# Kernel tuning notes

Hardware: AMD Instinct MI355X
Metric: run time of the kernel (lower is better)

Reference implementation:

```python
import jax, jax.numpy as jnp
from jax import lax
import numpy as np

D_MODEL = 1024
BATCH = 1
SEQ = 16384
DEPTH = 4
DEC_BATCH = 32
DEC_SEQ = 32
PAST_LEN = 2048

CHUNK = 64
D_FF = 4 * D_MODEL
N_AB_LAYERS = (DEPTH + 1) // 2
N_C_LAYERS = DEPTH // 2
RET_HEADS = 4
RET_DK = D_MODEL // 16
RET_DV = D_MODEL // 8
ROPE_BASE = 10000.0
HG_HEADS = 4
HG_DK = D_MODEL // 8
HG_DV = D_MODEL // 8
AB_IN = 2 * RET_HEADS * RET_DK + 2 * RET_HEADS * RET_DV + 2 * HG_HEADS * HG_DK + 2 * HG_HEADS * HG_DV
AB_OUT = RET_HEADS * RET_DV + HG_HEADS * HG_DV
RW_N = 64
RW_HEADS = D_MODEL // RW_N
RW_DECAY_LORA = 64
RW_AAA_LORA = 64
RW_MV_LORA = 32
RW_GATE_LORA = 160
NORM_EPS = 1e-6
RW_LN_EPS = 64e-5


def _rmsnorm(x, g):
    xf = x.astype(jnp.float32)
    y = xf * lax.rsqrt(jnp.mean(xf * xf, -1, keepdims=True) + NORM_EPS)
    return (y * g.astype(jnp.float32)).astype(x.dtype)


def _head_rms(o):
    return o * lax.rsqrt(jnp.mean(o * o, -1, keepdims=True) + NORM_EPS)


def _rotary(x, pos):
    half = x.shape[-1] // 2
    inv = ROPE_BASE ** (-jnp.arange(half, dtype=jnp.float32) / half)
    ang = pos[:, None] * inv[None, :]
    cos = jnp.cos(ang)[None, :, None, :]
    sin = jnp.sin(ang)[None, :, None, :]
    x1, x2 = x[..., :half], x[..., half:]
    return jnp.concatenate([x1 * cos - x2 * sin, x1 * sin + x2 * cos], -1)


def _chunked_scan(step, s0, *seqs):
    b, t = seqs[0].shape[:2]
    l = min(t, CHUNK)
    n = t // l
    blocks = tuple(jnp.moveaxis(a.reshape((b, n, l) + a.shape[2:]), 1, 0) for a in seqs)
    s, out = lax.scan(lambda s, xs: step(s, *xs), s0, blocks)
    out = jnp.moveaxis(out, 0, 1)
    return out.reshape((b, t) + out.shape[3:]), s


def _retention_step(s, q, k, v):
    l = q.shape[1]
    log_g = jnp.log1p(-jnp.exp2(-5.0 - jnp.arange(RET_HEADS, dtype=jnp.float32)))
    idx = jnp.arange(l, dtype=jnp.float32)
    rel = idx[:, None] - idx[None, :]
    dmat = jnp.exp(jnp.where(rel[None] >= 0, rel[None] * log_g[:, None, None], -jnp.inf))
    scores = jnp.einsum('bihd,bjhd->bhij', q, k) * dmat
    inner = jnp.einsum('bhij,bjhe->bihe', scores, v)
    cross = jnp.einsum('bihd,bhde->bihe', q, s) * jnp.exp((idx[:, None] + 1.0) * log_g[None, :])[None, :, :, None]
    k_dec = k * jnp.exp((l - 1.0 - idx)[:, None] * log_g[None, :])[None, :, :, None]
    s_new = jnp.exp(l * log_g)[None, :, None, None] * s + jnp.einsum('bjhd,bjhe->bhde', k_dec, v)
    return s_new, inner + cross


def _hgrn2_step(s, q, k, v, log_f):
    l = q.shape[1]
    b = jnp.cumsum(log_f, axis=1)
    causal = jnp.tril(jnp.ones((l, l), dtype=bool))
    diff = b[:, :, None] - b[:, None, :]
    decay = jnp.exp(jnp.where(causal[None, :, :, None, None], diff, -jnp.inf))
    attn = jnp.einsum('bihc,bjhc,bijhc->bhij', q, k, decay)
    inner = jnp.einsum('bhij,bjhe->bihe', attn, v)
    cross = jnp.einsum('bihc,bhce->bihe', q * jnp.exp(b), s)
    b_last = b[:, -1:]
    s_new = jnp.exp(b_last[:, 0])[..., None] * s + jnp.einsum('bjhc,bjhe->bhce', k * jnp.exp(b_last - b), v)
    return s_new, inner + cross


def _mix_ab(h, pos, s_ret, s_hg, w_in, lb, hg_g, w_out):
    f32 = jnp.float32
    bsz, t, _ = h.shape
    z = (h @ w_in).astype(f32)
    widths = [RET_HEADS * RET_DK] * 2 + [RET_HEADS * RET_DV] * 2 + [HG_HEADS * HG_DK] * 2 + [HG_HEADS * HG_DV] * 2
    cuts = [int(c) for c in np.cumsum(widths)[:-1]]
    q_a, k_a, v_a, g_a, q_b, f_b, i_b, g_b = jnp.split(z, cuts, axis=-1)
    q = _rotary(q_a.reshape(bsz, t, RET_HEADS, RET_DK), pos) * (RET_DK ** -0.5)
    k = _rotary(k_a.reshape(bsz, t, RET_HEADS, RET_DK), pos)
    v = v_a.reshape(bsz, t, RET_HEADS, RET_DV)
    o_a, s_ret = _chunked_scan(_retention_step, s_ret.astype(f32), q, k, v)
    o_a = _head_rms(o_a).reshape(bsz, t, -1) * jax.nn.silu(g_a)
    lb = lb.reshape(HG_HEADS, HG_DK)
    zf = f_b.reshape(bsz, t, HG_HEADS, HG_DK)
    log_f = jnp.logaddexp(jnp.log(lb), jnp.log1p(-lb) + jax.nn.log_sigmoid(zf))
    k_b = (1.0 - lb) * jax.nn.sigmoid(-zf)
    q_h = jax.nn.silu(q_b).reshape(bsz, t, HG_HEADS, HG_DK)
    v_h = i_b.reshape(bsz, t, HG_HEADS, HG_DV)
    o_b, s_hg = _chunked_scan(_hgrn2_step, s_hg.astype(f32), q_h, k_b, v_h, log_f)
    o_b = (_head_rms(o_b) * hg_g.astype(f32)).reshape(bsz, t, -1) * jax.nn.sigmoid(g_b)
    out = jnp.concatenate([o_a, o_b], -1).astype(h.dtype) @ w_out
    return out, s_ret, s_hg


def _mix_rwkv(h, shift, s_wkv, v_first, vres, mu, w_rkv, w0, w1, w2, a0, a1, a2, g1, g2, k_k, k_a, r_k, ln_g, ln_b, w_out):
    f32 = jnp.float32
    bsz, t, d = h.shape
    prev = jnp.concatenate([shift[:, None].astype(h.dtype), h[:, :-1]], axis=1)
    xx = prev - h
    xr, xw, xk, xv, xa, xg = [h + xx * mu[i] for i in range(6)]
    r = (xr @ w_rkv[0]).astype(f32)
    k = (xk @ w_rkv[1]).astype(f32)
    v = (xv @ w_rkv[2]).astype(f32)
    if vres is None:
        v_first = v
    else:
        v0, v1, v2 = vres
        v = v + (v_first - v) * jax.nn.sigmoid((v0 + (xv @ v1) @ v2).astype(f32))
    w = -jax.nn.softplus(-(w0 + jnp.tanh(xw @ w1) @ w2).astype(f32)) - 0.5
    decay = jnp.exp(-jnp.exp(w))
    a = jax.nn.sigmoid((a0 + (xa @ a1) @ a2).astype(f32))
    g = jax.nn.sigmoid(xg @ g1) @ g2
    heads = lambda u: u.reshape(bsz, t, RW_HEADS, RW_N)
    kk = heads(k * k_k)
    kk = kk / jnp.maximum(jnp.sqrt(jnp.sum(kk * kk, -1, keepdims=True)), 1e-12)
    k_h = heads(k * (1.0 + (a - 1.0) * k_a))
    r_h, v_h, w_h, a_h = heads(r), heads(v), heads(decay), heads(a)

    def step(s, inp):
        r_t, w_t, k_t, v_t, kk_t, a_t = inp
        sa = jnp.einsum('bhij,bhj->bhi', s, -kk_t)
        s = s * w_t[:, :, None, :] + sa[..., None] * (kk_t * a_t)[:, :, None, :] + v_t[..., None] * k_t[:, :, None, :]
        return s, jnp.einsum('bhij,bhj->bhi', s, r_t)

    tm = lambda u: jnp.moveaxis(u, 1, 0)
    s_wkv, y = lax.scan(step, s_wkv.astype(f32), tuple(tm(u) for u in (r_h, w_h, k_h, v_h, kk, a_h)))
    y = tm(y)
    mean = jnp.mean(y, -1, keepdims=True)
    var = jnp.mean(jnp.square(y - mean), -1, keepdims=True)
    y = ((y - mean) * lax.rsqrt(var + RW_LN_EPS)).reshape(bsz, t, d) * ln_g + ln_b
    y = y + (jnp.sum(r_h * k_h * r_k, -1, keepdims=True) * v_h).reshape(bsz, t, d)
    out = (y * g).astype(h.dtype) @ w_out
    return out, s_wkv, h[:, -1], v_first


def _trunk(x, c, pos, s_ret, s_hg, s_wkv, s_shift, W):
    lb_all = jnp.cumsum(jax.nn.softmax(W['hg_lb'].astype(jnp.float32), axis=0), axis=0)
    lb_all = lb_all - lb_all[:1]
    cond = jax.nn.silu(c)
    new_ret, new_hg, new_wkv, new_shift = [], [], [], []
    v_first = None
    for layer in range(DEPTH):
        mod = cond @ W['mod_w'][layer] + W['mod_b'][layer]
        sh1, sc1, gt1, sh2, sc2, gt2 = [u[:, None] for u in jnp.split(mod, 6, axis=-1)]
        hmix = _rmsnorm(x, W['norm_mix_g'][layer]) * (1.0 + sc1) + sh1
        m = layer // 2
        if layer % 2 == 0:
            out, r_s, h_s = _mix_ab(hmix, pos, s_ret[m], s_hg[m], W['ab_w_in'][m], lb_all[m], W['hg_norm_g'][m], W['ab_w_out'][m])
            new_ret.append(r_s)
            new_hg.append(h_s)
        else:
            vres = None if m == 0 else (W['rw_v0'][m - 1], W['rw_v1'][m - 1], W['rw_v2'][m - 1])
            out, w_s, sh_s, v_first = _mix_rwkv(hmix, s_shift[m], s_wkv[m], v_first, vres, W['rw_mu'][m], W['rw_w_rkv'][m], W['rw_w0'][m], W['rw_w1'][m], W['rw_w2'][m], W['rw_a0'][m], W['rw_a1'][m], W['rw_a2'][m], W['rw_g1'][m], W['rw_g2'][m], W['rw_k_k'][m], W['rw_k_a'][m], W['rw_r_k'][m], W['rw_ln_g'][m], W['rw_ln_b'][m], W['rw_w_out'][m])
            new_wkv.append(w_s)
            new_shift.append(sh_s)
        x = x + gt1 * out
        hmlp = _rmsnorm(x, W['norm_mlp_g'][layer]) * (1.0 + sc2) + sh2
        x = x + gt2 * (jnp.square(jax.nn.relu(hmlp @ W['mlp_w1'][layer])) @ W['mlp_w2'][layer])
    y = _rmsnorm(x, W['final_g'])
    return (y, jnp.stack(new_ret).astype(s_ret.dtype), jnp.stack(new_hg).astype(s_hg.dtype),
            jnp.stack(new_wkv).astype(s_wkv.dtype), jnp.stack(new_shift).astype(s_shift.dtype))


def setup_inputs(seed: int = 0) -> dict:
    key = jax.random.key(seed)
    ks = iter(jax.random.split(key, 64))
    f32 = jnp.float32

    def nrm(shape, scale):
        return scale * jax.random.normal(next(ks), shape, f32)

    def uni(shape, lo, hi):
        return jax.random.uniform(next(ks), shape, f32, lo, hi)

    d = D_MODEL
    return {
        'x_prompt': nrm((BATCH, SEQ, d), 1.0),
        'x_sample': nrm((DEC_BATCH, DEC_SEQ, d), 1.0),
        'state_ret': nrm((N_AB_LAYERS, DEC_BATCH, RET_HEADS, RET_DK, RET_DV), 0.5),
        'state_hgrn': nrm((N_AB_LAYERS, DEC_BATCH, HG_HEADS, HG_DK, HG_DV), 0.5),
        'state_wkv': nrm((N_C_LAYERS, DEC_BATCH, RW_HEADS, RW_N, RW_N), 0.3),
        'state_shift': nrm((N_C_LAYERS, DEC_BATCH, d), 1.0),
        'c_prompt': nrm((BATCH, d), 1.0),
        'c_sample': nrm((DEC_BATCH, d), 1.0),
        'mod_w': nrm((DEPTH, d, 6 * d), 0.5 * d ** -0.5),
        'mod_b': nrm((DEPTH, 6 * d), 0.02),
        'norm_mix_g': 1.0 + nrm((DEPTH, d), 0.05),
        'norm_mlp_g': 1.0 + nrm((DEPTH, d), 0.05),
        'final_g': 1.0 + nrm((d,), 0.05),
        'mlp_w1': nrm((DEPTH, d, D_FF), d ** -0.5),
        'mlp_w2': nrm((DEPTH, D_FF, d), D_FF ** -0.5),
        'ab_w_in': nrm((N_AB_LAYERS, d, AB_IN), d ** -0.5),
# ... rest of the reference not shown
```

## Files before the change

### kernel.hip

```cpp
#include <hip/hip_runtime.h>
#include <cstdio>
#include <cstdint>

#define LAS __attribute__((address_space(3)))
#define GAS __attribute__((address_space(1)))
typedef unsigned short bf16_t;
typedef short bf16x8 __attribute__((ext_vector_type(8)));
typedef float f32x4 __attribute__((ext_vector_type(4)));
typedef float f32x2 __attribute__((ext_vector_type(2)));
typedef unsigned u32x4 __attribute__((ext_vector_type(4)));
typedef unsigned u32x2 __attribute__((ext_vector_type(2)));

#ifndef LOCAL_SKIP
#define LOCAL_SKIP 0
#endif
constexpr int D = 1024, MP = 16384, MS = 1024, M = MP + MS, NSEQ = 33, DFF = 4096, ABIN = 3584;
constexpr int NCHUNK = 288;
constexpr int SLOT_E = 4 * 8192 + 4 * 16384;
constexpr float NORM_EPS = 1e-6f, RW_LN_EPS = 64e-5f;

constexpr size_t MiB = 1u << 20;
constexpr size_t WS_CTL = 0, WS_MOD = 1 * MiB, ZERO_BYTES = 65536;
constexpr size_t WS_ROPE = 5 * MiB;
constexpr size_t WS_ARENA = 10 * MiB;
// ... 219 lines not shown
                else if (c < 160) { dst = 768 + c; act = 3; }
                if (dst >= 0) {
#pragma unroll
                    for (int ai = 0; ai < 2; ++ai)
#pragma unroll
                        for (int m = 0; m < 4; ++m) { const size_t r = (size_t)(row0 + ai * HALF + m * 16); f32x4 v0 = acc[ai][bj][m][0], v1 = acc[ai][bj][m][1];
#pragma unroll
                            for (int q = 0; q < 4; ++q) { v0[q] = act_apply(v0[q], act); v1[q] = act_apply(v1[q], act); }
                            u32x4 w; w.x = cvt_pk_bf16(v0[0], v0[1]); w.y = cvt_pk_bf16(v0[2], v0[3]); w.z = cvt_pk_bf16(v1[0], v1[1]); w.w = cvt_pk_bf16(v1[2], v1[3]);
                            *(u32x4*)(LO + r * 1024 + dst) = w; } } }
        }
    }
};
struct EpiRes {
    static constexpr bool PERM = false;
    float* X; const float* modl; int goff;
    __device__ __forceinline__ void operator()(const f32x4 (&acc)[2][2][4][2], const Unit& u, int wr, int wc, int fr, int fq) const {
        const int col0 = u.pn * BM + wc * 32 + 4 * fq;
#pragma unroll
        for (int ai = 0; ai < 2; ++ai)
#pragma unroll
            for (int m = 0; m < 4; ++m) { const int r = u.pm * BM + ai * HALF + wr * 64 + m * 16 + fr; const float* gp = modl + (size_t)seq_of_row(r) * 6144 + goff + col0; float* xp = X + (size_t)r * D + col0;
#pragma unroll
                for (int bj = 0; bj < 2; ++bj)
#pragma unroll
                    for (int n = 0; n < 2; ++n) { const f32x4 gv = *(const f32x4*)(gp + bj * HALF + n * 16); f32x4 xv = *(f32x4*)(xp + bj * HALF + n * 16);
                        xv = xv + gv * acc[ai][bj][m][n]; *(f32x4*)(xp + bj * HALF + n * 16) = xv; }
                asm volatile("" ::: "memory"); }
    }
};
struct EpiLora2 {
    static constexpr bool PERM = false;
    bf16_t* WLOG; bf16_t* Aout; bf16_t* G; bf16_t* RKV; const bf16_t* vf; const float* w0; const float* a0; const float* v0;
    template <int GRP> __device__ __forceinline__ void run(const f32x4 (&acc)[2][2][4][2], const Unit& u, int wr, int wc, int fr, int fq) const {
        const int col0 = (u.pn & 3) * BM + wc * 32 + 4 * fq;
#pragma unroll
        for (int ai = 0; ai < 2; ++ai)
#pragma unroll
            for (int m = 0; m < 4; ++m) { const size_t r = (size_t)(u.pm * BM + ai * HALF + wr * 64 + m * 16 + fr);
#pragma unroll
                for (int bj = 0; bj < 2; ++bj)
// ... 205 lines not shown
        __syncthreads();
#pragma unroll
        for (int s = 0; s < NSEQ; ++s) red[(F.wave * NSEQ + s) * 64 + lane] = acc[s];
        __syncthreads();
        for (int i = tid; i < NSEQ * 64; i += NT) { const int s = i >> 6, c = i & 63; float t = F.in[I_MODB][l * 6144 + (task % 96) * 64 + c];
#pragma unroll
            for (int q = 0; q < 8; ++q) t += red[(q * NSEQ + s) * 64 + c];
            MOD[((size_t)l * NSEQ + s) * 6144 + (task % 96) * 64 + c] = t; }
    }
    __syncthreads();
}

__device__ __forceinline__ void prologue(Frame& F) {
    const int tid = otid(); const int lane = tid & 63; (void)lane;
    const int gt = F.vcu * NT + tid, NG = F.G * NT;
    { const f32x4* xp = (const f32x4*)F.in[I_XP]; const f32x4* xs = (const f32x4*)F.in[I_XS]; f32x4* o = (f32x4*)F.out;
      for (int i = gt; i < M * (D / 4); i += NG) o[i] = (i < MP * (D / 4)) ? xp[i] : xs[i - MP * (D / 4)]; }
    { f32x2* tab = (f32x2*)(F.ws + WS_ROPE);
      for (int i = gt; i < 16384 * 32; i += NG) { const int p = i >> 5, d = i & 31; double rev = (double)p * ROPE_REV[d]; rev -= floor(rev); const float fr = (float)rev;
          tab[i] = (f32x2){__builtin_amdgcn_cosf(fr), __builtin_amdgcn_sinf(fr)}; } }
    { unsigned* z = (unsigned*)(F.ws + WS_XN0); for (int i = gt; i < 512; i += NG) z[i] = 0u; }
    { float* SC = (float*)(F.ws + WS_MOD + 3584 * 1024);
      for (int i = gt; i < NSEQ * D; i += NG) { const int s = i >> 10, k = i & 1023; const float c = (s == 0) ? F.in[I_CP][k] : F.in[I_CS][(size_t)(s - 1) * D + k]; SC[i] = siluf_(c); } }
    convert_layer_weights(F, 0);
}

template <int MODE> __device__ __forceinline__ void norm_row(Frame& F, int layer, int r, f32x4 (&v)[4], const float* MOD, const float* gvec, int lane) {
    const int m = layer >> 1; const int shoff = (MODE == 2) ? 3072 : 0, scoff = (MODE == 2) ? 4096 : 1024;
    bf16_t* XN = (bf16_t*)(F.ws + WS_XN); bf16_t* PREVS = (bf16_t*)(F.ws + WS_PREVS);
    float* xrow = F.out + (size_t)r * D; float s2 = 0.f;
#pragma unroll
    for (int j = 0; j < 4; ++j) s2 += (v[j].x * v[j].x + v[j].y * v[j].y) + (v[j].z * v[j].z + v[j].w * v[j].w);
// ... 2 lines not shown
#pragma unroll
    for (int j = 0; j < 4; ++j) { const int c = 4 * lane + 256 * j; const f32x4 g4 = *(const f32x4*)(gvec + c); f32x4 o = v[j] * rstd * g4;
        if (MODE == 3) { *((f32x4*)xrow + lane + 64 * j) = o; continue; }
        const f32x4 sc = *(const f32x4*)(mp + scoff + c), sh = *(const f32x4*)(mp + shoff + c);
        o = o * (1.f + sc) + sh;
        const unsigned long long pk = (unsigned long long)pk2(o.x, o.y) | ((unsigned long long)pk2(o.z, o.w) << 32);
        *(unsigned long long*)(XN + (size_t)r * D + c) = pk;
        if (MODE == 1) {
            if (r >= MP) { const int t = (r - MP) & 31; if (t < 31) *(unsigned long long*)(PREVS + (size_t)(r - MP + 1) * D + c) = pk;
                else *(f32x4*)(F.out + O_SHS + ((size_t)m * 32 + ((r - MP) >> 5)) * D + c) = o;
                if (t == 0) { const f32x4 ss = *(const f32x4*)(F.in[I_SSHIFT] + ((size_t)m * 32 + ((r - MP) >> 5)) * D + c);
                    *(unsigned long long*)(PREVS + (size_t)(r - MP) * D + c) = (unsigned long long)pk2(ss.x, ss.y) | ((unsigned long long)pk2(ss.z, ss.w) << 32); } }
            else if (r == MP - 1) *(f32x4*)(F.out + O_SHP + (size_t)m * D + c) = o;
        } }
}
template <int MODE, int PEND = 0> __device__ __forceinline__ void norm_pass(Frame& F, int layer, int player = 0, int pgoff = 0) {
    const int tid = otid(); const int lane = tid & 63;
    const int gw = F.vcu * NWAVES + F.wave, NGW = F.G * NWAVES;
    const float* MOD = (const float*)(F.ws + WS_MOD) + (size_t)layer * NSEQ * 6144;
    const float* gvec = (MODE == 3) ? F.in[I_FINALG] : (MODE == 2 ? F.in[I_NMLPG] + layer * D : F.in[I_NMIXG] + layer * D);
    LAS float* xs = (LAS float*)F.lds;
    if constexpr (PEND > 0) {
        __syncthreads();
        const float* gmod = (const float*)(F.ws + WS_MOD) + (size_t)player * NSEQ * 6144 + pgoff;
#pragma unroll
        for (int q = 0; q < 2; ++q) { const int idx = tid + q * NT, rr = idx >> 8, c4 = (idx & 255) * 4; const int r = MP + 4 * F.vcu + rr; if (4 * F.vcu + rr < MS) {
                const int pn = c4 >> 8; const float* pb = (const float*)(F.ws + WS_PART) + ((size_t)((((r >> 8) - 64) * 4 + pn) * PEND) << 16) + (r & 255) * 256 + (c4 & 255);
                f32x4 acc = (f32x4){0.f, 0.f, 0.f, 0.f};
#pragma unroll
                for (int ks = 0; ks < PEND; ++ks) acc += *(const f32x4*)(pb + ((size_t)ks << 16));
                const f32x4 g4 = *(const f32x4*)(gmod + (size_t)seq_of_row(r) * 6144 + c4); f32x4 x4 = *(const f32x4*)(F.out + (size_t)r * D + c4);
                x4 = x4 + g4 * acc; *(f32x4*)(F.out + (size_t)r * D + c4) = x4; *(LAS f32x4*)(xs + rr * 1024 + c4) = x4; } }
        __syncthreads();
    }
    for (int r = gw; r < MP; r += NGW) {
        const f32x4* xr = (const f32x4*)(F.out + (size_t)r * D) + lane; f32x4 v[4];
#pragma unroll
        for (int j = 0; j < 4; ++j) v[j] = xr[64 * j];
        norm_row<MODE>(F, layer, r, v, MOD, gvec, lane);
    }
    if (F.wave < 4 && 4 * F.vcu + F.wave < MS) { const int r = MP + 4 * F.vcu + F.wave; f32x4 v[4];
#pragma unroll
        for (int j = 0; j < 4; ++j) { if constexpr (PEND > 0) v[j] = *(const LAS f32x4*)(xs + F.wave * 1024 + 4 * lane + 256 * j); else v[j] = *((const f32x4*)(F.out + (size_t)r * D) + lane + 64 * j); }
        norm_row<MODE>(F, layer, r, v, MOD, gvec, lane); }
}

template <int MT, int NTT> __device__ __forceinline__ void wave_mm_nt(f32x4 (&acc)[MT][NTT], const LAS bf16_t* X, int ldx, const LAS bf16_t* Y, int ldy, int K, int fr, int fq) {
    for (int k0 = 0; k0 < K; k0 += 32) {
        bf16x8 xa[MT], yb[NTT];
#pragma unroll
        for (int i = 0; i < MT; ++i) xa[i] = *(const LAS bf16x8*)(X + (16 * i + fr) * ldx + k0 + 8 * fq);
#pragma unroll
        for (int j = 0; j < NTT; ++j) yb[j] = *(const LAS bf16x8*)(Y + (16 * j + fr) * ldy + k0 + 8 * fq);
#pragma unroll
        for (int i = 0; i < MT; ++i)
#pragma unroll
            for (int j = 0; j < NTT; ++j) acc[i][j] = __builtin_amdgcn_mfma_f32_16x16x32_bf16(yb[j], xa[i], acc[i][j], 0, 0, 0);
    }
// ... 353 lines not shown
#pragma unroll
              for (int q = 0; q < 4; ++q) y[0][q] = *(const LAS f32x4*)(Y0L + (w * 16 + fr) * 68 + q * 16 + 4 * fq);
              wave_mm_nt<1, 4>(y, RLs + w * 16 * 72, 72, Sl, 72, 64, fr, fq);
              rwkv_out_epilogue<DRY>(F, m, y[0], (size_t)(r0 + w * 16 + fr), h, fq); }
          else if (w < 6) { const int mi = w - 2; f32x4 tl[1][4];
#pragma unroll
              for (int q = 0; q < 4; ++q) { const int j = q * 16 + 4 * fq; const f32x4 sv = *(const f32x4*)(sin_ + (mi * 16 + fr) * 64 + j), gl4 = *(const LAS f32x4*)(GLV + j), qv = *(const LAS f32x4*)(QTL + (mi * 16 + fr) * 68 + j);
                  tl[0][q] = (f32x4){__expf(gl4[0]) * sv[0] + qv[0], __expf(gl4[1]) * sv[1] + qv[1], __expf(gl4[2]) * sv[2] + qv[2], __expf(gl4[3]) * sv[3] + qv[3]}; }
              wave_mm_nt<1, 4>(tl, Sl + mi * 16 * 72, 72, PL, 72, 64, fr, fq);
#pragma unroll
              for (int q = 0; q < 4; ++q) *(f32x4*)(sout + (mi * 16 + fr) * 64 + q * 16 + 4 * fq) = tl[0][q]; }
      }
    }
}

constexpr int SC_GRP = 4, SC_CH = 8192 + 2048 + 256, SC_BUF = SC_GRP * SC_CH;
__device__ __forceinline__ void rwkv_scan_phase(Frame& F, int layer) {
    const int tid = otid(); const int lane = tid & 63, m = layer >> 1; const int b = blockIdx.x;
    if (b >= 64) return;
    const int h = b >> 2, sl = b & 3;
    const unsigned char* REC = F.ws + WS_REC;
    constexpr int NV = SC_BUF / 16;
    constexpr int NPT = (NV + NT - 1) / NT;
    constexpr int DEPTH = 4;
    struct RegSet { u32x4 v[NPT]; };
    RegSet sets[DEPTH];
    unsigned poff[NPT], pdst[NPT];
#pragma unroll
    for (int q = 0; q < NPT; ++q) { int v = tid + q * NT; v = v < NV ? v : NV - 1; const int cc = v / (SC_CH / 16), o = (v % (SC_CH / 16)) * 16;
        poff[q] = (unsigned)(cc * REC_B + o + (o >= 10240 ? 6144 : (o >= 8192 ? sl * 2048 : 0))); pdst[q] = (unsigned)(v * 16); }
    auto issue = [&](int g, RegSet& st) { const unsigned char* gb = REC + ((size_t)h * 256 + g * SC_GRP) * REC_B;
#pragma unroll
        for (int q = 0; q < NPT; ++q) st.v[q] = *(const u32x4*)(gb + poff[q]); };
    auto commit = [&](int buf, const RegSet& st) {
#pragma unroll
        for (int q = 0; q < NPT; ++q) *(LAS u32x4*)(F.lds + buf * SC_BUF + pdst[q]) = st.v[q]; };
    const int ci = lane & 15, q4 = lane >> 4, i = 16 * sl + ci;
    f32x4 T[4];
#pragma unroll
    for (int mm = 0; mm < 4; ++mm) T[mm] = (f32x4){0.f, 0.f, 0.f, 0.f};
    bf16_t* TST = (bf16_t*)(F.ws + WS_TST);
    constexpr int NG = 256 / SC_GRP;
    static_assert(NG % DEPTH == 0, "scan groups vs prefetch depth");
    issue(0, sets[0]);
#pragma unroll
    for (int d = 1; d < DEPTH; ++d) issue(d, sets[d]);
    commit(0, sets[0]);
    for (int g0 = 0; g0 < NG; g0 += DEPTH) {
#pragma unroll
        for (int dd = 0; dd < DEPTH; ++dd) { const int g = g0 + dd;
        if (g + DEPTH < NG) issue(g + DEPTH, sets[dd]);
        __syncthreads();
        if (F.wave == 0) {
            const LAS unsigned char* base = F.lds + (g & 1) * SC_BUF;
#pragma unroll 1
            for (int cc = 0; cc < SC_GRP; ++cc) { const int c = g * SC_GRP + cc; const LAS unsigned char* cb = base + cc * SC_CH;
                bf16_t* tdst = TST + (((size_t)h * 256 + c) * 64 + i) * 64;
                bf16x8 Tf[2];
#pragma unroll
                for (int mm = 0; mm < 4; ++mm) { u32x2 p; p.x = pk2(T[mm][0], T[mm][1]); p.y = pk2(T[mm][2], T[mm][3]); *(u32x2*)(tdst + 16 * mm + 4 * q4) = p;
                    Tf[mm >> 1][(mm & 1) * 4 + 0] = (short)(p.x & 0xffffu); Tf[mm >> 1][(mm & 1) * 4 + 1] = (short)(p.x >> 16); Tf[mm >> 1][(mm & 1) * 4 + 2] = (short)(p.y & 0xffffu); Tf[mm >> 1][(mm & 1) * 4 + 3] = (short)(p.y >> 16); }
#pragma unroll
                for (int mm = 0; mm < 4; ++mm) { const int j = 16 * mm + 4 * q4; const f32x4 gv = *(const LAS f32x4*)(cb + 10240 + j * 4); const u32x2 qv = *(const LAS u32x2*)(cb + 8192 + (ci * 64 + j) * 2);
                    f32x4 acc = (f32x4){gv[0] * T[mm][0] + bflo(qv.x), gv[1] * T[mm][1] + bfhi(qv.x), gv[2] * T[mm][2] + bflo(qv.y), gv[3] * T[mm][3] + bfhi(qv.y)};
#pragma unroll
                    for (int s = 0; s < 2; ++s) { const bf16x8 pf = *(const LAS bf16x8*)(cb + ((16 * mm + ci) * 64 + 32 * s + 8 * q4) * 2); acc = __builtin_amdgcn_mfma_f32_16x16x32_bf16(pf, Tf[s], acc, 0, 0, 0); }
                    T[mm] = acc; } }
        }
        __syncthreads();
        if (g + 1 < NG) commit((g + 1) & 1, sets[(dd + 1) % DEPTH]);
        }
    }
    if (F.wave == 0) { float* outp = F.out + O_WKVP + ((size_t)m * 16 + h) * 4096 + (size_t)i * 64;
#pragma unroll
        for (int mm = 0; mm < 4; ++mm) *(f32x4*)(outp + 16 * mm + 4 * q4) = T[mm]; }
}

template <bool DRY = false> __device__ __forceinline__ void rwkv_output_phase(Frame& F, int layer) {
    const int tid = otid(); const int lane = tid & 63, fr = lane & 15, fq = lane >> 4, m = layer >> 1;
    const bf16_t* RKV = (const bf16_t*)(F.ws + WS_RKV); const bf16_t* TST = (const bf16_t*)(F.ws + WS_TST);
    const int gw = F.vcu * NWAVES + F.wave, NGW = F.G * NWAVES;
    for (int u = gw; u < 256 * 16 * 4; u += NGW) { const int it = u & 3, h = (u >> 2) & 15, c = u >> 6;
        const size_t row = (size_t)(64 * c + 16 * it + fr); const bf16_t* ts = TST + ((size_t)h * 256 + c) * 4096;
        f32x4 y[4];
#pragma unroll
        for (int nt = 0; nt < 4; ++nt) { const u32x2 yv = *(const u32x2*)(RKV + row * 3072 + h * 64 + 16 * nt + 4 * fq); y[nt] = (f32x4){bflo(yv.x), bfhi(yv.x), bflo(yv.y), bfhi(yv.y)}; }
#pragma unroll
        for (int s = 0; s < 2; ++s) { const bf16x8 xa = *(const bf16x8*)(RKV + row * 3072 + 1024 + h * 64 + 32 * s + 8 * fq);
#pragma unroll
            for (int nt = 0; nt < 4; ++nt) { const bf16x8 yb = *(const bf16x8*)(ts + (16 * nt + fr) * 64 + 32 * s + 8 * fq); y[nt] = __builtin_amdgcn_mfma_f32_16x16x32_bf16(yb, xa, y[nt], 0, 0, 0); } }
// ... 11 lines not shown
#endif
#define REP(k) (((REP_MASK) >> (k)) & 1u)
#ifndef LOCAL_SKIP
#define LOCAL_SKIP 0
#endif
#ifndef EXTRA_BARS
#define EXTRA_BARS 0
#endif
template <int layer> __device__ __forceinline__ void layer_body(Frame& F, const XcdBarrier& bar) {
    unsigned char* ws = F.ws; unsigned char* ar = ws + WS_ARENA;
    bf16_t* XN = (bf16_t*)(ws + WS_XN);
    const float* MOD = (const float*)(ws + WS_MOD);
    constexpr int m = layer >> 1; const float* modl = MOD + (size_t)layer * NSEQ * 6144;
    PH(1) for (int rep = 0; rep <= (int)REP(1); ++rep) if (layer > 0) convert_layer_weights(F, layer);
    if constexpr ((layer & 1) == 0) {
        PH(2) for (int rep = 0; rep <= (int)REP(2); ++rep) { if constexpr (layer == 0) norm_pass<0>(F, layer); else norm_pass<0, 16>(F, layer, layer - 1, 5120); }
        GRID_BAR();
        PH(3) { using GC = pg8::Geo<D, D, D, 30, 0, 1 << 20, 0>; pg8::Gemm<GC> g{XN, (const bf16_t*)(ar + AR_WIN), nullptr}; pg8::StaticOrder S; S.init(M, ABIN, F.G, (int)blockIdx.x);
          pg8::EpiBf16<0> E{(bf16_t*)(ws + WS_Z), ABIN};
          pg8::gemm_phase<pg8::EpiBf16<0>, pg8::StaticOrder, GC, true, true>(F.lds, g, S, E);
          if (REP(3)) { pg8::EpiNull<true> EN; pg8::gemm_phase<pg8::EpiNull<true>, pg8::StaticOrder, GC, true, true>(F.lds, g, S, EN); } }
        GRID_BAR();
        PH(4) for (int rep = 0; rep <= (int)REP(4); ++rep) for (int u = F.vcu; u < NCHUNK * 8; u += F.G) { const int c = u >> 3, hh = u & 7;
            if (c < 256) { if (hh < 4) ab_summary_unit<64, false>(F, layer, c, hh); else ab_summary_unit<64, true>(F, layer, c, hh - 4); }
            else { if (hh < 4) ab_summary_unit<32, false>(F, layer, c, hh); else ab_summary_unit<32, true>(F, layer, c, hh - 4); } }
        GRID_BAR();
        PH(5) { if (REP(5)) ab_scan<true>(F, layer); ab_scan<false>(F, layer); }
        GRID_BAR();
        PH(6) for (int rep = 0; rep <= (int)REP(6); ++rep) for (int u = F.vcu; u < NCHUNK * 8; u += F.G) { const int c = u >> 3, hh = u & 7;
            if (c < 256) { if (hh < 4) ab_output_unit<64, false>(F, layer, c, hh); else ab_output_unit<64, true>(F, layer, c, hh - 4); }
            else { if (hh < 4) ab_output_unit<32, false>(F, layer, c, hh); else ab_output_unit<32, true>(F, layer, c, hh - 4); } }
        GRID_BAR();
        PH(7) { using GC = pg8::Geo<D, D, D, 30, 0, 1 << 20, 0>; pg8::Gemm<GC> g{XN, (const bf16_t*)(ar + AR_WOUT), nullptr}; pg8::StaticOrder S; S.init(MP, D, F.G, (int)blockIdx.x);
          pg8::EpiRes E{F.out, modl, 2048};
          pg8::gemm_phase<pg8::EpiRes, pg8::StaticOrder, GC, true, true>(F.lds, g, S, E);
          if (REP(7)) { pg8::EpiNull<false> EN; pg8::gemm_phase<pg8::EpiNull<false>, pg8::StaticOrder, GC, true, true>(F.lds, g, S, EN); }
          using GC2 = pg8::Geo<D, D, 256, 30, 0, 1 << 20, 0, true>; pg8::Gemm<GC2> g2{XN, (const bf16_t*)(ar + AR_WOUT), nullptr}; pg8::SplitOrder S2{F.vcu, 4};
          pg8::EpiPartial E2{(float*)(ws + WS_PART), 4};
          pg8::gemm_phase<pg8::EpiPartial, pg8::SplitOrder, GC2, true, true>(F.lds, g2, S2, E2); }
        GRID_BAR();
    } else {
        PH(8) for (int rep = 0; rep <= (int)REP(8); ++rep) norm_pass<1, 16>(F, layer, layer - 1, 5120);
        GRID_BAR();
        PH(9) { using GC = pg8::Geo<D, 2048, 2048, 30, 0, 16, -4096>; pg8::Gemm<GC> g{XN, (const bf16_t*)(ar + AR_WC1), (const bf16_t*)(ws + WS_PREVS)}; pg8::StaticOrder S; S.init(M, 3584, F.G, (int)blockIdx.x);
          pg8::EpiRkv E{(bf16_t*)(ws + WS_RKV), (bf16_t*)(ws + WS_LO), (m == 0) ? (bf16_t*)(ws + WS_VFIRST) : nullptr};
          pg8::gemm_phase<pg8::EpiRkv, pg8::StaticOrder, GC, true, true>(F.lds, g, S, E);
          if (REP(9)) { pg8::EpiNull<true> EN; pg8::gemm_phase<pg8::EpiNull<true>, pg8::StaticOrder, GC, true, true>(F.lds, g, S, EN); } }
        GRID_BAR();
        PH(10) { using GC = pg8::Geo<D, 256, 256, 2, 256, 1 << 20, 0>; pg8::Gemm<GC> g{(const bf16_t*)(ws + WS_LO), (const bf16_t*)(ar + AR_WC2), nullptr}; pg8::StaticOrder S; S.init(M, 4096, F.G, (int)blockIdx.x);
          pg8::EpiLora2 E{(bf16_t*)(ws + WS_WLOG), XN, (bf16_t*)(ws + WS_G), (bf16_t*)(ws + WS_RKV), (m == 1) ? (const bf16_t*)(ws + WS_VFIRST) : nullptr,
                          F.in[I_RW0] + m * D, F.in[I_RA0] + m * D, F.in[I_RV0]};
          pg8::gemm_phase<pg8::EpiLora2, pg8::StaticOrder, GC, true, true>(F.lds, g, S, E);
          if (REP(10)) { pg8::EpiNull<false> EN; pg8::gemm_phase<pg8::EpiNull<false>, pg8::StaticOrder, GC, true, true>(F.lds, g, S, EN); } }
        GRID_BAR();
        PH(11) { RawRegs raw; const int tid0 = otid(); int u = F.vcu; if (u < NCHUNK * 16) rwkv_load_raw(F, u, tid0, raw);
          for (; u < NCHUNK * 16; u += F.G) { const int c = u >> 4, hh = u & 15, un = (u + F.G < NCHUNK * 16) ? u + F.G : -1;
              if (c < 256) rwkv_local_unit<64>(F, layer, c, hh, raw, un); else rwkv_local_unit<32>(F, layer, c, hh, raw, un); } }
        GRID_BAR();
        PH(17) for (int rep = 0; rep <= (int)REP(17); ++rep) rwkv_scan_phase(F, layer);
        GRID_BAR();
        PH(18) { if (REP(18)) rwkv_output_phase<true>(F, layer); rwkv_output_phase<false>(F, layer); }
        GRID_BAR();
        PH(12) { using GC = pg8::Geo<3072, D, D, 30, 0, 1 << 20, 0>; pg8::Gemm<GC> g{(const bf16_t*)(ws + WS_RKV), (const bf16_t*)(ar + AR_WO), nullptr}; pg8::StaticOrder S; S.init(MP, D, F.G, (int)blockIdx.x);
          pg8::EpiRes E{F.out, modl, 2048};
          pg8::gemm_phase<pg8::EpiRes, pg8::StaticOrder, GC, true, true>(F.lds, g, S, E);
          if (REP(12)) { pg8::EpiNull<false> EN; pg8::gemm_phase<pg8::EpiNull<false>, pg8::StaticOrder, GC, true, true>(F.lds, g, S, EN); }
          using GC2 = pg8::Geo<3072, D, 256, 30, 0, 1 << 20, 0, true>; pg8::Gemm<GC2> g2{(const bf16_t*)(ws + WS_RKV), (const bf16_t*)(ar + AR_WO), nullptr}; pg8::SplitOrder S2{F.vcu, 4};
          pg8::EpiPartial E2{(float*)(ws + WS_PART), 4};
          pg8::gemm_phase<pg8::EpiPartial, pg8::SplitOrder, GC2, true, true>(F.lds, g2, S2, E2); }
        GRID_BAR();
    }
    PH(13) for (int rep = 0; rep <= (int)REP(13); ++rep) norm_pass<2, 4>(F, layer, layer, 2048);
    GRID_BAR();
    PH(14) { using GC = pg8::Geo<D, D, D, 30, 0, 1 << 20, 0>; pg8::Gemm<GC> g{XN, (const bf16_t*)(ar + AR_W1), nullptr}; pg8::StaticOrder S; S.init(M, DFF, F.G, (int)blockIdx.x);
      pg8::EpiBf16<1> E{(bf16_t*)(ws + WS_H), DFF};
      pg8::gemm_phase<pg8::EpiBf16<1>, pg8::StaticOrder, GC, true, true>(F.lds, g, S, E);
          if (REP(14)) { pg8::EpiNull<true> EN; pg8::gemm_phase<pg8::EpiNull<true>, pg8::StaticOrder, GC, true, true>(F.lds, g, S, EN); } }
    GRID_BAR();
    PH(15) { using GC = pg8::Geo<DFF, DFF, DFF, 30, 0, 1 << 20, 0>; pg8::Gemm<GC> g{(const bf16_t*)(ws + WS_H), (const bf16_t*)(ar + AR_W2), nullptr}; pg8::StaticOrder S; S.init(MP, D, F.G, (int)blockIdx.x);
      pg8::EpiRes E{F.out, modl, 5120};
      for (int xb = 0; xb < EXTRA_BARS; ++xb) GRID_BAR();
      pg8::gemm_phase<pg8::EpiRes, pg8::StaticOrder, GC, true, true>(F.lds, g, S, E);
      if (REP(15)) { pg8::EpiNull<false> EN; pg8::gemm_phase<pg8::EpiNull<false>, pg8::StaticOrder, GC, true, true>(F.lds, g, S, EN); }
      using GC2 = pg8::Geo<DFF, DFF, 256, 30, 0, 1 << 20, 0, true>; pg8::Gemm<GC2> g2{(const bf16_t*)(ws + WS_H), (const bf16_t*)(ar + AR_W2), nullptr}; pg8::SplitOrder S2{F.vcu, 16};
      pg8::EpiPartial E2{(float*)(ws + WS_PART), 16};
      pg8::gemm_phase<pg8::EpiPartial, pg8::SplitOrder, GC2, true, true>(F.lds, g2, S2, E2); }
    GRID_BAR();
}

__global__ void __launch_bounds__(NT, 2) fwd_kernel(Args args) {
    extern __shared__ __attribute__((aligned(16))) unsigned char lds[];
    Frame F;
    F.lds = (LAS unsigned char*)lds; F.MISC = (volatile LAS unsigned*)(F.lds + MISC_OFF);
    F.wave = __builtin_amdgcn_readfirstlane(threadIdx.x >> 6);
    F.G = gridDim.x; { const int bx = blockIdx.x; F.vcu = (F.G % 8 == 0) ? (bx % 8) * (F.G / 8) + bx / 8 : bx; }
// ... 33 lines not shown
```

Before: 4.424 ms.

## Drop input copy prologue and warp-specialize RWKV scan with padded LDS layout

Removes the prologue that copied x_prompt/x_sample into the output buffer, so layer 0 norm and residual epilogues read the input tensors directly. This saves a full pass of reads and writes over the activations. The RWKV-7 chunk scan is split by wave: non-zero waves stream chunk records into double-buffered LDS, and wave 0 only runs the serial MFMA recurrence. That recurrence now uses a padded (144-byte stride) layout and prefetches the next chunk's operands. The block-to-head mapping also changes. The cost is fewer loader threads, an extra barrier per group, and a more complex handshake.

```diff
diff --git a/kernel.hip b/kernel.hip
--- a/kernel.hip
+++ b/kernel.hip
@@ -257,17 +257,17 @@
 };
 struct EpiRes {
     static constexpr bool PERM = false;
-    float* X; const float* modl; int goff;
+    float* X; const float* modl; int goff; const float* Xin;
     __device__ __forceinline__ void operator()(const f32x4 (&acc)[2][2][4][2], const Unit& u, int wr, int wc, int fr, int fq) const {
         const int col0 = u.pn * BM + wc * 32 + 4 * fq;
 #pragma unroll
         for (int ai = 0; ai < 2; ++ai)
 #pragma unroll
-            for (int m = 0; m < 4; ++m) { const int r = u.pm * BM + ai * HALF + wr * 64 + m * 16 + fr; const float* gp = modl + (size_t)seq_of_row(r) * 6144 + goff + col0; float* xp = X + (size_t)r * D + col0;
+            for (int m = 0; m < 4; ++m) { const int r = u.pm * BM + ai * HALF + wr * 64 + m * 16 + fr; const float* gp = modl + (size_t)seq_of_row(r) * 6144 + goff + col0; float* xp = X + (size_t)r * D + col0; const float* xi = Xin + (size_t)r * D + col0;
 #pragma unroll
                 for (int bj = 0; bj < 2; ++bj)
 #pragma unroll
-                    for (int n = 0; n < 2; ++n) { const f32x4 gv = *(const f32x4*)(gp + bj * HALF + n * 16); f32x4 xv = *(f32x4*)(xp + bj * HALF + n * 16);
+                    for (int n = 0; n < 2; ++n) { const f32x4 gv = *(const f32x4*)(gp + bj * HALF + n * 16); f32x4 xv = *(const f32x4*)(xi + bj * HALF + n * 16);
                         xv = xv + gv * acc[ai][bj][m][n]; *(f32x4*)(xp + bj * HALF + n * 16) = xv; }
                 asm volatile("" ::: "memory"); }
     }
@@ -503,8 +503,6 @@
 __device__ __forceinline__ void prologue(Frame& F) {
     const int tid = otid(); const int lane = tid & 63; (void)lane;
     const int gt = F.vcu * NT + tid, NG = F.G * NT;
-    { const f32x4* xp = (const f32x4*)F.in[I_XP]; const f32x4* xs = (const f32x4*)F.in[I_XS]; f32x4* o = (f32x4*)F.out;
-      for (int i = gt; i < M * (D / 4); i += NG) o[i] = (i < MP * (D / 4)) ? xp[i] : xs[i - MP * (D / 4)]; }
     { f32x2* tab = (f32x2*)(F.ws + WS_ROPE);
       for (int i = gt; i < 16384 * 32; i += NG) { const int p = i >> 5, d = i & 31; double rev = (double)p * ROPE_REV[d]; rev -= floor(rev); const float fr = (float)rev;
           tab[i] = (f32x2){__builtin_amdgcn_cosf(fr), __builtin_amdgcn_sinf(fr)}; } }
@@ -537,7 +535,7 @@
             else if (r == MP - 1) *(f32x4*)(F.out + O_SHP + (size_t)m * D + c) = o;
         } }
 }
-template <int MODE, int PEND = 0> __device__ __forceinline__ void norm_pass(Frame& F, int layer, int player = 0, int pgoff = 0) {
+template <int MODE, int PEND = 0, bool FIRSTP = false, bool FIRSTS = false> __device__ __forceinline__ void norm_pass(Frame& F, int layer, int player = 0, int pgoff = 0) {
     const int tid = otid(); const int lane = tid & 63;
     const int gw = F.vcu * NWAVES + F.wave, NGW = F.G * NWAVES;
     const float* MOD = (const float*)(F.ws + WS_MOD) + (size_t)layer * NSEQ * 6144;
@@ -552,19 +550,19 @@
                 f32x4 acc = (f32x4){0.f, 0.f, 0.f, 0.f};
 #pragma unroll
                 for (int ks = 0; ks < PEND; ++ks) acc += *(const f32x4*)(pb + ((size_t)ks << 16));
-                const f32x4 g4 = *(const f32x4*)(gmod + (size_t)seq_of_row(r) * 6144 + c4); f32x4 x4 = *(const f32x4*)(F.out + (size_t)r * D + c4);
+                const f32x4 g4 = *(const f32x4*)(gmod + (size_t)seq_of_row(r) * 6144 + c4); f32x4 x4 = FIRSTS ? *(const f32x4*)(F.in[I_XS] + (size_t)(r - MP) * D + c4) : *(const f32x4*)(F.out + (size_t)r * D + c4);
                 x4 = x4 + g4 * acc; *(f32x4*)(F.out + (size_t)r * D + c4) = x4; *(LAS f32x4*)(xs + rr * 1024 + c4) = x4; } }
         __syncthreads();
     }
     for (int r = gw; r < MP; r += NGW) {
-        const f32x4* xr = (const f32x4*)(F.out + (size_t)r * D) + lane; f32x4 v[4];
+        const f32x4* xr = (const f32x4*)((FIRSTP ? F.in[I_XP] : F.out) + (size_t)r * D) + lane; f32x4 v[4];
 #pragma unroll
         for (int j = 0; j < 4; ++j) v[j] = xr[64 * j];
         norm_row<MODE>(F, layer, r, v, MOD, gvec, lane);
     }
     if (F.wave < 4 && 4 * F.vcu + F.wave < MS) { const int r = MP + 4 * F.vcu + F.wave; f32x4 v[4];
 #pragma unroll
-        for (int j = 0; j < 4; ++j) { if constexpr (PEND > 0) v[j] = *(const LAS f32x4*)(xs + F.wave * 1024 + 4 * lane + 256 * j); else v[j] = *((const f32x4*)(F.out + (size_t)r * D) + lane + 64 * j); }
+        for (int j = 0; j < 4; ++j) { if constexpr (PEND > 0) v[j] = *(const LAS f32x4*)(xs + F.wave * 1024 + 4 * lane + 256 * j); else v[j] = *((const f32x4*)(FIRSTS ? F.in[I_XS] + (size_t)(r - MP) * D : F.out + (size_t)r * D) + lane + 64 * j); }
         norm_row<MODE>(F, layer, r, v, MOD, gvec, lane); }
 }
 
@@ -948,66 +946,90 @@
     }
 }
 
-constexpr int SC_GRP = 4, SC_CH = 8192 + 2048 + 256, SC_BUF = SC_GRP * SC_CH;
-__device__ __forceinline__ void rwkv_scan_phase(Frame& F, int layer) {
+constexpr int SC_GRP = 4, SC_CH = 8192 + 2048 + 256, SC_LCH = 9216 + 2304 + 256, SC_LBUF = SC_GRP * SC_LCH;
+template <int SKIP = 0> __device__ __forceinline__ void rwkv_scan_phase(Frame& F, int layer) {
     const int tid = otid(); const int lane = tid & 63, m = layer >> 1; const int b = blockIdx.x;
     if (b >= 64) return;
-    const int h = b >> 2, sl = b & 3;
+    const int h = 2 * (b & 7) + (b >> 5), sl = (b >> 3) & 3;
     const unsigned char* REC = F.ws + WS_REC;
-    constexpr int NV = SC_BUF / 16;
-    constexpr int NPT = (NV + NT - 1) / NT;
-    constexpr int DEPTH = 4;
-    struct RegSet { u32x4 v[NPT]; };
-    RegSet sets[DEPTH];
-    unsigned poff[NPT], pdst[NPT];
-#pragma unroll
-    for (int q = 0; q < NPT; ++q) { int v = tid + q * NT; v = v < NV ? v : NV - 1; const int cc = v / (SC_CH / 16), o = (v % (SC_CH / 16)) * 16;
-        poff[q] = (unsigned)(cc * REC_B + o + (o >= 10240 ? 6144 : (o >= 8192 ? sl * 2048 : 0))); pdst[q] = (unsigned)(v * 16); }
-    auto issue = [&](int g, RegSet& st) { const unsigned char* gb = REC + ((size_t)h * 256 + g * SC_GRP) * REC_B;
-#pragma unroll
-        for (int q = 0; q < NPT; ++q) st.v[q] = *(const u32x4*)(gb + poff[q]); };
-    auto commit = [&](int buf, const RegSet& st) {
-#pragma unroll
-        for (int q = 0; q < NPT; ++q) *(LAS u32x4*)(F.lds + buf * SC_BUF + pdst[q]) = st.v[q]; };
-    const int ci = lane & 15, q4 = lane >> 4, i = 16 * sl + ci;
-    f32x4 T[4];
-#pragma unroll
-    for (int mm = 0; mm < 4; ++mm) T[mm] = (f32x4){0.f, 0.f, 0.f, 0.f};
-    bf16_t* TST = (bf16_t*)(F.ws + WS_TST);
-    constexpr int NG = 256 / SC_GRP;
+    constexpr int NG = 256 / SC_GRP, DEPTH = 4;
     static_assert(NG % DEPTH == 0, "scan groups vs prefetch depth");
-    issue(0, sets[0]);
-#pragma unroll
-    for (int d = 1; d < DEPTH; ++d) issue(d, sets[d]);
-    commit(0, sets[0]);
-    for (int g0 = 0; g0 < NG; g0 += DEPTH) {
-#pragma unroll
-        for (int dd = 0; dd < DEPTH; ++dd) { const int g = g0 + dd;
-        if (g + DEPTH < NG) issue(g + DEPTH, sets[dd]);
-        __syncthreads();
-        if (F.wave == 0) {
-            const LAS unsigned char* base = F.lds + (g & 1) * SC_BUF;
-#pragma unroll 1
-            for (int cc = 0; cc < SC_GRP; ++cc) { const int c = g * SC_GRP + cc; const LAS unsigned char* cb = base + cc * SC_CH;
-                bf16_t* tdst = TST + (((size_t)h * 256 + c) * 64 + i) * 64;
-                bf16x8 Tf[2];
-#pragma unroll
-                for (int mm = 0; mm < 4; ++mm) { u32x2 p; p.x = pk2(T[mm][0], T[mm][1]); p.y = pk2(T[mm][2], T[mm][3]); *(u32x2*)(tdst + 16 * mm + 4 * q4) = p;
-                    Tf[mm >> 1][(mm & 1) * 4 + 0] = (short)(p.x & 0xffffu); Tf[mm >> 1][(mm & 1) * 4 + 1] = (short)(p.x >> 16); Tf[mm >> 1][(mm & 1) * 4 + 2] = (short)(p.y & 0xffffu); Tf[mm >> 1][(mm & 1) * 4 + 3] = (short)(p.y >> 16); }
-#pragma unroll
-                for (int mm = 0; mm < 4; ++mm) { const int j = 16 * mm + 4 * q4; const f32x4 gv = *(const LAS f32x4*)(cb + 10240 + j * 4); const u32x2 qv = *(const LAS u32x2*)(cb + 8192 + (ci * 64 + j) * 2);
-                    f32x4 acc = (f32x4){gv[0] * T[mm][0] + bflo(qv.x), gv[1] * T[mm][1] + bfhi(qv.x), gv[2] * T[mm][2] + bflo(qv.y), gv[3] * T[mm][3] + bfhi(qv.y)};
-#pragma unroll
-                    for (int s = 0; s < 2; ++s) { const bf16x8 pf = *(const LAS bf16x8*)(cb + ((16 * mm + ci) * 64 + 32 * s + 8 * q4) * 2); acc = __builtin_amdgcn_mfma_f32_16x16x32_bf16(pf, Tf[s], acc, 0, 0, 0); }
-                    T[mm] = acc; } }
+    if (F.wave != 0) {
+        constexpr int NV = SC_GRP * SC_CH / 16, NLT = NT - 64, NPT = (NV + NLT - 1) / NLT;
+        struct RegSet { u32x4 v[NPT]; };
+        RegSet sets[DEPTH];
+        unsigned poff[NPT], pdst[NPT];
+#pragma unroll
+        for (int q = 0; q < NPT; ++q) { int v = (tid - 64) + q * NLT; v = v < NV ? v : NV - 1; const int cc = v / (SC_CH / 16), o = (v % (SC_CH / 16)) * 16;
+            poff[q] = (unsigned)(cc * REC_B + o + (o >= 10240 ? 6144 : (o >= 8192 ? sl * 2048 : 0)));
+            const int lo = (o < 8192) ? (o >> 7) * 144 + (o & 127) : (o < 10240) ? 9216 + ((o - 8192) >> 7) * 144 + ((o - 8192) & 127) : 9216 + 2304 + (o - 10240);
+            pdst[q] = (unsigned)(cc * SC_LCH + lo); }
+        auto issue = [&](int g, RegSet& st) { const unsigned char* gb = REC + ((size_t)h * 256 + g * SC_GRP) * REC_B;
+#pragma unroll
+            for (int q = 0; q < NPT; ++q) st.v[q] = *(const u32x4*)(gb + poff[q]); };
+        auto commit = [&](int buf, const RegSet& st) {
+#pragma unroll
+            for (int q = 0; q < NPT; ++q) *(LAS u32x4*)(F.lds + buf * SC_LBUF + pdst[q]) = st.v[q]; };
+        if (!(SKIP & 2)) {
+#pragma unroll
+            for (int d = 0; d < DEPTH; ++d) issue(d, sets[d]);
+            commit(0, sets[0]); }
+        for (int g0 = 0; g0 < NG; g0 += DEPTH) {
+#pragma unroll
+            for (int dd = 0; dd < DEPTH; ++dd) { const int g = g0 + dd;
+                if (!(SKIP & 2)) { if (g > 0 && g + DEPTH - 1 < NG) issue(g + DEPTH - 1, sets[(dd + DEPTH - 1) % DEPTH]); }
+                __syncthreads();
+                __syncthreads();
+                if (!(SKIP & 2)) { if (g + 1 < NG) commit((g + 1) & 1, sets[(dd + 1) % DEPTH]); } }
         }
-        __syncthreads();
-        if (g + 1 < NG) commit((g + 1) & 1, sets[(dd + 1) % DEPTH]);
+    } else {
+        const int ci = lane & 15, q4 = lane >> 4, i = 16 * sl + ci;
+        f32x4 T[4];
+#pragma unroll
+        for (int mm = 0; mm < 4; ++mm) T[mm] = (f32x4){0.f, 0.f, 0.f, 0.f};
+        bf16_t* TST = (bf16_t*)(F.ws + WS_TST);
+        const unsigned pfo = (unsigned)(ci * 144 + q4 * 16);
+        for (int g = 0; g < NG; ++g) {
+            __syncthreads();
+            if (!(SKIP & 1)) {
+                const LAS unsigned char* base = F.lds + (g & 1) * SC_LBUF;
+                bf16x8 pf[4][2];
+#pragma unroll
+                for (int mm = 0; mm < 4; ++mm)
+#pragma unroll
+                    for (int s = 0; s < 2; ++s) pf[mm][s] = *(const LAS bf16x8*)(base + pfo + mm * 2304 + s * 64);
+#pragma unroll
+                for (int cc = 0; cc < SC_GRP; ++cc) { const int c = g * SC_GRP + cc; const LAS unsigned char* cb = base + cc * SC_LCH;
+                    bf16_t* tdst = TST + (((size_t)h * 256 + c) * 64 + i) * 64;
+                    f32x4 gv[4]; u32x2 qv[4];
+#pragma unroll
+                    for (int mm = 0; mm < 4; ++mm) { const int j = 16 * mm + 4 * q4; gv[mm] = *(const LAS f32x4*)(cb + 9216 + 2304 + j * 4); qv[mm] = *(const LAS u32x2*)(cb + 9216 + ci * 144 + j * 2); }
+                    bf16x8 pn[4][2];
+                    if (cc + 1 < SC_GRP) {
+#pragma unroll
+                        for (int mm = 0; mm < 4; ++mm)
+#pragma unroll
+                            for (int s = 0; s < 2; ++s) pn[mm][s] = *(const LAS bf16x8*)(cb + SC_LCH + pfo + mm * 2304 + s * 64); }
+                    bf16x8 Tf[2];
+#pragma unroll
+                    for (int mm = 0; mm < 4; ++mm) { u32x2 p; p.x = pk2(T[mm][0], T[mm][1]); p.y = pk2(T[mm][2], T[mm][3]); *(u32x2*)(tdst + 16 * mm + 4 * q4) = p;
+                        Tf[mm >> 1][(mm & 1) * 4 + 0] = (short)(p.x & 0xffffu); Tf[mm >> 1][(mm & 1) * 4 + 1] = (short)(p.x >> 16); Tf[mm >> 1][(mm & 1) * 4 + 2] = (short)(p.y & 0xffffu); Tf[mm >> 1][(mm & 1) * 4 + 3] = (short)(p.y >> 16); }
+#pragma unroll
+                    for (int mm = 0; mm < 4; ++mm) {
+                        f32x4 acc = (f32x4){gv[mm][0] * T[mm][0] + bflo(qv[mm].x), gv[mm][1] * T[mm][1] + bfhi(qv[mm].x), gv[mm][2] * T[mm][2] + bflo(qv[mm].y), gv[mm][3] * T[mm][3] + bfhi(qv[mm].y)};
+                        acc = __builtin_amdgcn_mfma_f32_16x16x32_bf16(pf[mm][0], Tf[0], acc, 0, 0, 0); acc = __builtin_amdgcn_mfma_f32_16x16x32_bf16(pf[mm][1], Tf[1], acc, 0, 0, 0);
+                        T[mm] = acc; }
+                    if (cc + 1 < SC_GRP) {
+#pragma unroll
+                        for (int mm = 0; mm < 4; ++mm) { pf[mm][0] = pn[mm][0]; pf[mm][1] = pn[mm][1]; } }
+                }
+            }
+            __syncthreads();
         }
-    }
-    if (F.wave == 0) { float* outp = F.out + O_WKVP + ((size_t)m * 16 + h) * 4096 + (size_t)i * 64;
-#pragma unroll
-        for (int mm = 0; mm < 4; ++mm) *(f32x4*)(outp + 16 * mm + 4 * q4) = T[mm]; }
+        float* outp = F.out + O_WKVP + ((size_t)m * 16 + h) * 4096 + (size_t)i * 64;
+#pragma unroll
+        for (int mm = 0; mm < 4; ++mm) *(f32x4*)(outp + 16 * mm + 4 * q4) = T[mm];
+    }
 }
 
 template <bool DRY = false> __device__ __forceinline__ void rwkv_output_phase(Frame& F, int layer) {
@@ -1049,7 +1071,7 @@
     constexpr int m = layer >> 1; const float* modl = MOD + (size_t)layer * NSEQ * 6144;
     PH(1) for (int rep = 0; rep <= (int)REP(1); ++rep) if (layer > 0) convert_layer_weights(F, layer);
     if constexpr ((layer & 1) == 0) {
-        PH(2) for (int rep = 0; rep <= (int)REP(2); ++rep) { if constexpr (layer == 0) norm_pass<0>(F, layer); else norm_pass<0, 16>(F, layer, layer - 1, 5120); }
+        PH(2) for (int rep = 0; rep <= (int)REP(2); ++rep) { if constexpr (layer == 0) norm_pass<0, 0, true, true>(F, layer); else norm_pass<0, 16>(F, layer, layer - 1, 5120); }
         GRID_BAR();
         PH(3) { using GC = pg8::Geo<D, D, D, 30, 0, 1 << 20, 0>; pg8::Gemm<GC> g{XN, (const bf16_t*)(ar + AR_WIN), nullptr}; pg8::StaticOrder S; S.init(M, ABIN, F.G, (int)blockIdx.x);
           pg8::EpiBf16<0> E{(bf16_t*)(ws + WS_Z), ABIN};
@@ -1067,7 +1089,7 @@
             else { if (hh < 4) ab_output_unit<32, false>(F, layer, c, hh); else ab_output_unit<32, true>(F, layer, c, hh - 4); } }
         GRID_BAR();
         PH(7) { using GC = pg8::Geo<D, D, D, 30, 0, 1 << 20, 0>; pg8::Gemm<GC> g{XN, (const bf16_t*)(ar + AR_WOUT), nullptr}; pg8::StaticOrder S; S.init(MP, D, F.G, (int)blockIdx.x);
-          pg8::EpiRes E{F.out, modl, 2048};
+          pg8::EpiRes E{F.out, modl, 2048, (layer == 0) ? F.in[I_XP] : F.out};
           pg8::gemm_phase<pg8::EpiRes, pg8::StaticOrder, GC, true, true>(F.lds, g, S, E);
           if (REP(7)) { pg8::EpiNull<false> EN; pg8::gemm_phase<pg8::EpiNull<false>, pg8::StaticOrder, GC, true, true>(F.lds, g, S, EN); }
           using GC2 = pg8::Geo<D, D, 256, 30, 0, 1 << 20, 0, true>; pg8::Gemm<GC2> g2{XN, (const bf16_t*)(ar + AR_WOUT), nullptr}; pg8::SplitOrder S2{F.vcu, 4};
@@ -1092,12 +1114,12 @@
           for (; u < NCHUNK * 16; u += F.G) { const int c = u >> 4, hh = u & 15, un = (u + F.G < NCHUNK * 16) ? u + F.G : -1;
               if (c < 256) rwkv_local_unit<64>(F, layer, c, hh, raw, un); else rwkv_local_unit<32>(F, layer, c, hh, raw, un); } }
         GRID_BAR();
-        PH(17) for (int rep = 0; rep <= (int)REP(17); ++rep) rwkv_scan_phase(F, layer);
+        PH(17) { if (REP(17)) rwkv_scan_phase<LOCAL_SKIP>(F, layer); rwkv_scan_phase<0>(F, layer); }
         GRID_BAR();
         PH(18) { if (REP(18)) rwkv_output_phase<true>(F, layer); rwkv_output_phase<false>(F, layer); }
         GRID_BAR();
         PH(12) { using GC = pg8::Geo<3072, D, D, 30, 0, 1 << 20, 0>; pg8::Gemm<GC> g{(const bf16_t*)(ws + WS_RKV), (const bf16_t*)(ar + AR_WO), nullptr}; pg8::StaticOrder S; S.init(MP, D, F.G, (int)blockIdx.x);
-          pg8::EpiRes E{F.out, modl, 2048};
+          pg8::EpiRes E{F.out, modl, 2048, F.out};
           pg8::gemm_phase<pg8::EpiRes, pg8::StaticOrder, GC, true, true>(F.lds, g, S, E);
           if (REP(12)) { pg8::EpiNull<false> EN; pg8::gemm_phase<pg8::EpiNull<false>, pg8::StaticOrder, GC, true, true>(F.lds, g, S, EN); }
           using GC2 = pg8::Geo<3072, D, 256, 30, 0, 1 << 20, 0, true>; pg8::Gemm<GC2> g2{(const bf16_t*)(ws + WS_RKV), (const bf16_t*)(ar + AR_WO), nullptr}; pg8::SplitOrder S2{F.vcu, 4};
@@ -1105,7 +1127,7 @@
           pg8::gemm_phase<pg8::EpiPartial, pg8::SplitOrder, GC2, true, true>(F.lds, g2, S2, E2); }
         GRID_BAR();
     }
-    PH(13) for (int rep = 0; rep <= (int)REP(13); ++rep) norm_pass<2, 4>(F, layer, layer, 2048);
+    PH(13) for (int rep = 0; rep <= (int)REP(13); ++rep) norm_pass<2, 4, false, (layer == 0)>(F, layer, layer, 2048);
     GRID_BAR();
     PH(14) { using GC = pg8::Geo<D, D, D, 30, 0, 1 << 20, 0>; pg8::Gemm<GC> g{XN, (const bf16_t*)(ar + AR_W1), nullptr}; pg8::StaticOrder S; S.init(M, DFF, F.G, (int)blockIdx.x);
       pg8::EpiBf16<1> E{(bf16_t*)(ws + WS_H), DFF};
@@ -1113,7 +1135,7 @@
           if (REP(14)) { pg8::EpiNull<true> EN; pg8::gemm_phase<pg8::EpiNull<true>, pg8::StaticOrder, GC, true, true>(F.lds, g, S, EN); } }
     GRID_BAR();
     PH(15) { using GC = pg8::Geo<DFF, DFF, DFF, 30, 0, 1 << 20, 0>; pg8::Gemm<GC> g{(const bf16_t*)(ws + WS_H), (const bf16_t*)(ar + AR_W2), nullptr}; pg8::StaticOrder S; S.init(MP, D, F.G, (int)blockIdx.x);
-      pg8::EpiRes E{F.out, modl, 5120};
+      pg8::EpiRes E{F.out, modl, 5120, F.out};
       for (int xb = 0; xb < EXTRA_BARS; ++xb) GRID_BAR();
       pg8::gemm_phase<pg8::EpiRes, pg8::StaticOrder, GC, true, true>(F.lds, g, S, E);
       if (REP(15)) { pg8::EpiNull<false> EN; pg8::gemm_phase<pg8::EpiNull<false>, pg8::StaticOrder, GC, true, true>(F.lds, g, S, EN); }
```

New measurement: 4.331 ms. 1.02x faster.
